# Optimization experiments

Measured on AMD Instinct MI355X. Metric: run time of the kernel, lower is better.

## Reference

```python
"""One hybrid decoder layer (DEPTH layers) with parallel head groups.

Inputs:  x   (BATCH, SEQ, D_MODEL) float32 residual stream
         mem (BATCH, MEM_LEN, D_MODEL) float32 fixed memory tokens
Output:  (BATCH, SEQ, D_MODEL)

Per layer (sandwich RMSNorm around every sub-layer):
  1. macaron half-step SwiGLU FFN (residual weight 1/2)
  2. parallel token mixing: ONE combined input projection whose columns are split into
     a chunked causal spatial-gating group (gMLP SGU, 4 channel groups) and a
     stick-breaking attention group (8 heads); each group output is RMS-normalised,
     concatenated, and sent through ONE output projection
  3. cross-attention (4 heads) into the memory tokens
  4. macaron half-step SwiGLU FFN (residual weight 1/2)
  5. block-final RMSNorm (Conformer-style)
"""
import jax, jax.numpy as jnp
from jax import lax

D_MODEL = 1024
BATCH = 4
SEQ = 4096
DEPTH = 1

MEM_LEN = 256
MIX_WIDTH = D_MODEL
SGU_WIDTH = MIX_WIDTH // 2
SGU_GROUPS = 4
SGU_GROUP_DIM = SGU_WIDTH // SGU_GROUPS
CHUNK = 128
SB_WIDTH = MIX_WIDTH - SGU_WIDTH
SB_HEAD_DIM = 64
SB_HEADS = SB_WIDTH // SB_HEAD_DIM
Q_BLOCK = 128
XA_HEADS = 4
XA_HEAD_DIM = D_MODEL // XA_HEADS
D_FF = ((8 * D_MODEL // 3 + 127) // 128) * 128
IN_COLS = 2 * SGU_WIDTH + 3 * SB_WIDTH
EPS = 1e-6


def rmsnorm(x, g):
    xf = x.astype(jnp.float32)
    y = xf * lax.rsqrt(jnp.mean(xf * xf, axis=-1, keepdims=True) + EPS)
    return (y * g.astype(jnp.float32)).astype(x.dtype)


def swiglu(x, w_gate, w_up, w_down):
    return (jax.nn.silu(x @ w_gate) * (x @ w_up)) @ w_down


def chunked_sgu(u, v, norm_g, norm_b, w_s, b_s):
    """u, v: (B, S, G, Dg). Returns u * (W_s^causal LN(v) + b) within 128-position chunks."""
    B, S, G, Dg = v.shape
    vf = v.astype(jnp.float32)
    mu = jnp.mean(vf, axis=-1, keepdims=True)
    var = jnp.mean((vf - mu) ** 2, axis=-1, keepdims=True)
    vn = ((vf - mu) * lax.rsqrt(var + EPS) * norm_g.astype(jnp.float32)
          + norm_b.astype(jnp.float32)).astype(v.dtype)
    vc = vn.reshape(B, S // CHUNK, CHUNK, G, Dg)
    causal = jnp.tril(jnp.ones((CHUNK, CHUNK), dtype=bool))
    w = jnp.where(causal[None], w_s, jnp.zeros_like(w_s)).astype(v.dtype)
    mixed = jnp.einsum('gts,bcsgd->bctgd', w, vc) + b_s.T.astype(v.dtype)[None, None, :, :, None]
    return u * mixed.reshape(B, S, G, Dg)


def stick_breaking_attention(q, k, v):
    """q, k, v: (B, H, S, Dh). A[t,s] = sigmoid(z_ts) * prod_{s<j<t} (1 - sigmoid(z_tj)), s < t."""
    B, H, S, Dh = q.shape
    scale = Dh ** -0.5
    outs = []
    for blk in range(S // Q_BLOCK):
        t0 = blk * Q_BLOCK
        t1 = t0 + Q_BLOCK
        qb = q[:, :, t0:t1]
        kb = k[:, :, :t1]
        vb = v[:, :, :t1]
        z = jnp.einsum('bhtd,bhsd->bhts', qb, kb,
                       preferred_element_type=jnp.float32) * scale
        t_idx = t0 + jnp.arange(Q_BLOCK)[:, None]
        s_idx = jnp.arange(t1)[None, :]
        strict = s_idx < t_idx
        log_beta = jax.nn.log_sigmoid(z)
        log_1m = jnp.where(strict, jax.nn.log_sigmoid(-z), 0.0)
        suffix = lax.cumsum(log_1m, axis=log_1m.ndim - 1, reverse=True) - log_1m
        a = jnp.where(strict, jnp.exp(log_beta + suffix), 0.0)
        outs.append(jnp.einsum('bhts,bhsd->bhtd', a.astype(v.dtype), vb))
    return jnp.concatenate(outs, axis=2)


def memory_cross_attention(x, memn, w_q, w_kv, w_o):
    B, S, D = x.shape
    M = memn.shape[1]
    q = (x @ w_q).reshape(B, S, XA_HEADS, XA_HEAD_DIM)
    kv = (memn @ w_kv).reshape(B, M, 2, XA_HEADS, XA_HEAD_DIM)
    k, v = kv[:, :, 0], kv[:, :, 1]
    logits = jnp.einsum('bshd,bmhd->bhsm', q, k,
                        preferred_element_type=jnp.float32) * (XA_HEAD_DIM ** -0.5)
    p = jax.nn.softmax(logits, axis=-1).astype(v.dtype)
    o = jnp.einsum('bhsm,bmhd->bshd', p, v).reshape(B, S, XA_HEADS * XA_HEAD_DIM)
    return o @ w_o


def setup_inputs(seed: int = 0) -> dict:
    key = jax.random.key(seed)
    ks = iter(jax.random.split(key, 40))
    L, D, F = DEPTH, D_MODEL, D_FF

    def nrm(shape, scale):
        return jax.random.normal(next(ks), shape, jnp.float32) * scale

    def gain(shape):
        return 1.0 + nrm(shape, 0.02)

    return {
        "x": nrm((BATCH, SEQ, D), 1.0),
        "mem": nrm((BATCH, MEM_LEN, D), 1.0),
        "ffn1_pre_g": gain((L, D)),
        "ffn1_post_g": gain((L, D)),
        "ffn1_w_gate": nrm((L, D, F), D ** -0.5),
        "ffn1_w_up": nrm((L, D, F), D ** -0.5),
        "ffn1_w_down": nrm((L, F, D), F ** -0.5),
        "mix_pre_g": gain((L, D)),
        "mix_post_g": gain((L, D)),
        "w_in": nrm((L, D, IN_COLS), D ** -0.5),
        "sgu_norm_g": gain((L, SGU_GROUPS, SGU_GROUP_DIM)),
        "sgu_norm_b": nrm((L, SGU_GROUPS, SGU_GROUP_DIM), 0.02),
        "sgu_w_s": nrm((L, SGU_GROUPS, CHUNK, CHUNK), CHUNK ** -0.5),
        "sgu_b_s": 1.0 + nrm((L, SGU_GROUPS, CHUNK), 0.02),
        "sgu_out_g": gain((L, SGU_WIDTH)),
        "sb_out_g": gain((L, SB_WIDTH)),
        "w_out": nrm((L, MIX_WIDTH, D), MIX_WIDTH ** -0.5),
        "xa_pre_g": gain((L, D)),
        "xa_post_g": gain((L, D)),
        "mem_norm_g": gain((L, D)),
        "xa_w_q": nrm((L, D, XA_HEADS * XA_HEAD_DIM), D ** -0.5),
        "xa_w_kv": nrm((L, D, 2 * XA_HEADS * XA_HEAD_DIM), D ** -0.5),
        "xa_w_o": nrm((L, XA_HEADS * XA_HEAD_DIM, D), (XA_HEADS * XA_HEAD_DIM) ** -0.5),
        "ffn2_pre_g": gain((L, D)),
        "ffn2_post_g": gain((L, D)),
        "ffn2_w_gate": nrm((L, D, F), D ** -0.5),
        "ffn2_w_up": nrm((L, D, F), D ** -0.5),
        "ffn2_w_down": nrm((L, F, D), F ** -0.5),
        "final_norm_g": gain((L, D)),
    }


def reference(x, mem, ffn1_pre_g, ffn1_post_g, ffn1_w_gate, ffn1_w_up, ffn1_w_down,
              mix_pre_g, mix_post_g, w_in, sgu_norm_g, sgu_norm_b, sgu_w_s, sgu_b_s,
              sgu_out_g, sb_out_g, w_out, xa_pre_g, xa_post_g, mem_norm_g, xa_w_q,
              xa_w_kv, xa_w_o, ffn2_pre_g, ffn2_post_g, ffn2_w_gate, ffn2_w_up,
              ffn2_w_down, final_norm_g):
    B, S, D = x.shape
    splits = [SGU_WIDTH, 2 * SGU_WIDTH, 2 * SGU_WIDTH + SB_WIDTH,
              2 * SGU_WIDTH + 2 * SB_WIDTH]
    h = x
    for l in range(DEPTH):
        f = swiglu(rmsnorm(h, ffn1_pre_g[l]), ffn1_w_gate[l], ffn1_w_up[l], ffn1_w_down[l])
        h = h + 0.5 * rmsnorm(f, ffn1_post_g[l])

        n = rmsnorm(h, mix_pre_g[l])
        proj = n @ w_in[l]
        u, vg, q, k, vs = jnp.split(proj, splits, axis=-1)
        u = jax.nn.gelu(u).reshape(B, S, SGU_GROUPS, SGU_GROUP_DIM)
        vg = jax.nn.gelu(vg).reshape(B, S, SGU_GROUPS, SGU_GROUP_DIM)
        out_a = chunked_sgu(u, vg, sgu_norm_g[l], sgu_norm_b[l],
                            sgu_w_s[l], sgu_b_s[l]).reshape(B, S, SGU_WIDTH)

        def heads(t):
            return t.reshape(B, S, SB_HEADS, SB_HEAD_DIM).transpose(0, 2, 1, 3)
        out_b = stick_breaking_attention(heads(q), heads(k), heads(vs))
        out_b = out_b.transpose(0, 2, 1, 3).reshape(B, S, SB_WIDTH)

        merged = jnp.concatenate([rmsnorm(out_a, sgu_out_g[l]),
                                  rmsnorm(out_b, sb_out_g[l])], axis=-1)
        h = h + rmsnorm(merged @ w_out[l], mix_post_g[l])

        c = memory_cross_attention(rmsnorm(h, xa_pre_g[l]), rmsnorm(mem, mem_norm_g[l]),
                                   xa_w_q[l], xa_w_kv[l], xa_w_o[l])
        h = h + rmsnorm(c, xa_post_g[l])

        f = swiglu(rmsnorm(h, ffn2_pre_g[l]), ffn2_w_gate[l], ffn2_w_up[l], ffn2_w_down[l])
        h = h + 0.5 * rmsnorm(f, ffn2_post_g[l])

        h = rmsnorm(h, final_norm_g[l])
    return h
```

## Files before the change

kernel.hip:

```cpp
#include <hip/hip_runtime.h>
#include <hip/hip_cooperative_groups.h>
#include <cstdio>
#include <cstdint>
namespace cg = cooperative_groups;
namespace pg8 {
#define PG8_LAS __attribute__((address_space(3)))
typedef unsigned short bf16_t;
typedef short bf16x8 __attribute__((ext_vector_type(8)));
typedef float f32x4 __attribute__((ext_vector_type(4)));
typedef unsigned u32x4 __attribute__((ext_vector_type(4)));
constexpr int BM = 256, BK = 64, HALF = 128, HTB = HALF * BK * 2  , STAGE_BYTES = 8 * HTB, NXCD = 8, WGM = 8;

__host__ __device__ __forceinline__ int lds_byte(int r, int c) { const int st = (r >> 4) * 2 + (c >> 5), rr = r & 15, cc = c & 31, ob = rr * 64 + cc * 2; return st * 1024 + (ob ^ (((ob >> 9) & 1) << 5)); }
__host__ __device__ __forceinline__ void stage_rc(int b, int& R, int& C) { const int st = b / 1024, sb = b % 1024, swz = sb ^ (((sb >> 9) & 1) << 5); R = (st >> 1) * 16 + swz / 64; C = (st & 1) * 32 + (swz % 64) / 2; }
__host__ __device__ __forceinline__ int perm32(int rho) { const int n = rho >> 4, i = rho & 15; return 8 * (i >> 2) + 4 * n + (i & 3); }

struct Unit { int pm, pn; };
struct Gemm { const bf16_t* A; const bf16_t* Bt; int M, N, K; };

struct StaticOrder {
    int nM, nN, nwg, G, c;
    __host__ __device__ void init(int M, int N, int G_, int c_) { nM = M / BM; nN = N / BM; nwg = nM * nN; G = G_; c = c_; }
    __host__ __device__ bool next(int i, Unit& u) const {
        const long L = (long)i * G + c; if (L >= nwg) return false;
        int wgid = (int)L; { const int q = nwg / NXCD, r = nwg % NXCD, xcd = wgid % NXCD, off = wgid / NXCD; wgid = (xcd < r ? xcd * (q + 1) : r * (q + 1) + (xcd - r) * q) + off; }
        const int nig = WGM * nN, gid = wgid / nig, fm = gid * WGM, gsz = (nM - fm) < WGM ? (nM - fm) : WGM;
        u.pm = fm + ((wgid % nig) % gsz); u.pn = (wgid % nig) / gsz; return true;
    }
    __device__ __forceinline__ void a_ready(const Unit&) const {}
    __device__ __forceinline__ void done(const Unit&) const {}
};

__device__ __forceinline__ unsigned cvt_pk_bf16(float lo, float hi) { unsigned r; asm volatile("v_cvt_pk_bf16_f32 %0, %1, %2" : "=v"(r) : "v"(lo), "v"(hi)); return r; }
typedef float f32x2 __attribute__((ext_vector_type(2)));
__device__ __forceinline__ float sigmoid_l2(float t) { return __builtin_amdgcn_rcpf(1.0f + __builtin_amdgcn_exp2f(-t)); }
__device__ __forceinline__ float silu_f(float g) { return g * sigmoid_l2(g * 1.4426950408889634f); }
__device__ __forceinline__ float gelu_tanh_f(float x) { const float u = x + 0.044715f * x * x * x; return x * sigmoid_l2(u * (2.0f * 0.7978845608028654f * 1.4426950408889634f)); }

struct EpiF32 {
    static constexpr bool PERM = false, AFTER_DRAIN = false;
    float* C; int ldc;
    __device__ __forceinline__ void operator()(const f32x4 (&acc)[2][2][4][2], const Unit& u, int wr, int wc, int fr, int fq) const {
        const int row0 = u.pm * BM + wr * 64 + fr, col0 = u.pn * BM + wc * 32 + 4 * fq;
#pragma unroll
        for (int ai = 0; ai < 2; ++ai)
#pragma unroll
            for (int m = 0; m < 4; ++m) { float* rowp = C + (size_t)(row0 + ai * HALF + m * 16) * ldc + col0;
#pragma unroll
                for (int bj = 0; bj < 2; ++bj)
#pragma unroll
                    for (int n = 0; n < 2; ++n) *(f32x4*)(rowp + bj * HALF + n * 16) = acc[ai][bj][m][n]; }
    }
};
struct EpiBf16P {
    static constexpr bool PERM = true, AFTER_DRAIN = false;
    bf16_t* O; int ldc; int split_cols; size_t split_stride; int n_gelu;
    __device__ __forceinline__ void operator()(const f32x4 (&acc)[2][2][4][2], const Unit& u, int wr, int wc, int fr, int fq) const {
        const int row0 = u.pm * BM + wr * 64 + fr; int colt = u.pn * BM; bf16_t* base = O; bool act = false;
        if (split_cols) { const int t = colt / split_cols; base += (size_t)t * split_stride; colt -= t * split_cols; act = t < n_gelu; }
        const int col0 = colt + wc * 32 + 8 * fq;
#pragma unroll
        for (int ai = 0; ai < 2; ++ai)
#pragma unroll
            for (int m = 0; m < 4; ++m) { bf16_t* rowp = base + (size_t)(row0 + ai * HALF + m * 16) * ldc + col0;
#pragma unroll
                for (int bj = 0; bj < 2; ++bj) { f32x4 v0 = acc[ai][bj][m][0], v1 = acc[ai][bj][m][1];
                    if (act) {
#pragma unroll
                        for (int j = 0; j < 4; ++j) { v0[j] = gelu_tanh_f(v0[j]); v1[j] = gelu_tanh_f(v1[j]); } }
                    u32x4 w; w.x = cvt_pk_bf16(v0[0], v0[1]); w.y = cvt_pk_bf16(v0[2], v0[3]); w.z = cvt_pk_bf16(v1[0], v1[1]); w.w = cvt_pk_bf16(v1[2], v1[3]);
                    *(u32x4*)(rowp + bj * HALF) = w; } }
    }
};
struct EpiSwiGLU {
    static constexpr bool PERM = true, AFTER_DRAIN = false;
    bf16_t* H; int ldh;
    __device__ __forceinline__ void operator()(const f32x4 (&acc)[2][2][4][2], const Unit& u, int wr, int wc, int fr, int fq) const {
        const int row0 = u.pm * BM + wr * 64 + fr, col0 = u.pn * HALF + wc * 32 + 8 * fq;
#pragma unroll
        for (int ai = 0; ai < 2; ++ai)
#pragma unroll
            for (int m = 0; m < 4; ++m) { bf16_t* rowp = H + (size_t)(row0 + ai * HALF + m * 16) * ldh + col0;
                f32x4 h0, h1;
#pragma unroll
                for (int j = 0; j < 4; ++j) { h0[j] = silu_f(acc[ai][0][m][0][j]) * acc[ai][1][m][0][j]; h1[j] = silu_f(acc[ai][0][m][1][j]) * acc[ai][1][m][1][j]; }
                u32x4 w; w.x = cvt_pk_bf16(h0[0], h0[1]); w.y = cvt_pk_bf16(h0[2], h0[3]); w.z = cvt_pk_bf16(h1[0], h1[1]); w.w = cvt_pk_bf16(h1[2], h1[3]);
                *(u32x4*)rowp = w; }
    }
};
template <class Epi, class Sched, bool ALIGN_EPI = false, bool SP2 = false>
__device__ __forceinline__ void gemm_phase(PG8_LAS unsigned char* lds, const Gemm g, const Sched& S, const Epi& E) {
// ... 109 lines not shown
#undef PG8_LDB
#undef PG8_MMA
#undef PG8_WAIT_V
#undef PG8_WAIT_L
#undef PG8_BAR
#undef PG8_SCHED
}
}
#ifndef PG8_SP2
#define PG8_SP2 true
#endif
#ifndef PG8_ALIGN
#define PG8_ALIGN true
#endif
#ifndef MK_PER_PHASE
#define MK_PER_PHASE 0
#endif

constexpr int NWAVES = 8;
constexpr int BATCH = 4, SEQ = 4096, D = 1024, FF = 2816, T = BATCH * SEQ, MEMLEN = 256, TM = BATCH * MEMLEN;
constexpr float EPS = 1e-6f;
constexpr float LOG2E = 1.4426950408889634f;
enum { I_X = 0, I_MEM, I_F1PRE, I_F1POST, I_F1WG, I_F1WU, I_F1WD, I_MIXPRE, I_MIXPOST, I_WIN, I_SGU_NG, I_SGU_NB, I_SGU_WS, I_SGU_BS, I_SGU_OG, I_SB_OG, I_WOUT,
       I_XAPRE, I_XAPOST, I_MEMG, I_XAWQ, I_XAWKV, I_XAWO, I_F2PRE, I_F2POST, I_F2WG, I_F2WU, I_F2WD, I_FINAL, N_IN };
constexpr size_t MiB = 1u << 20;
constexpr size_t WS_CTL = 0, CTL_ZERO_BYTES = 16384;
constexpr size_t WS_WGU1 = 2 * MiB, WS_WD1 = 13 * MiB, WS_WIN = 18 * MiB + 512 * 1024, WS_WOUT = 23 * MiB + 512 * 1024, WS_WQ = 25 * MiB + 512 * 1024,
                 WS_WKV = 27 * MiB + 512 * 1024, WS_WO = 31 * MiB + 512 * 1024, WS_WGU2 = 33 * MiB + 512 * 1024, WS_WD2 = 44 * MiB + 512 * 1024;
constexpr size_t WS_MEMN = 50 * MiB, WS_KMEM = 52 * MiB, WS_VMT = 54 * MiB;
constexpr size_t WS_XN = 56 * MiB;
constexpr size_t WS_HB = 88 * MiB;
constexpr size_t WS_U = 88 * MiB, WS_VG = 104 * MiB, WS_Q = 120 * MiB, WS_KK = 136 * MiB, WS_VT = 152 * MiB;
constexpr size_t WS_QX = 88 * MiB, WS_OC = 120 * MiB;
constexpr size_t WS_F = 176 * MiB, WS_END = 240 * MiB;
static_assert(WS_WGU1 + (size_t)2 * FF * D * 2 <= WS_WD1 && WS_WD1 + (size_t)D * FF * 2 <= WS_WIN && WS_WIN + (size_t)2560 * D * 2 <= WS_WOUT && WS_WGU2 + (size_t)2 * FF * D * 2 <= WS_WD2 && WS_WD2 + (size_t)D * FF * 2 <= WS_MEMN, "ws map");
static_assert(WS_HB + (size_t)T * FF * 2 <= WS_F, "ws map");

constexpr int LDS_BYTES = 147456;
constexpr int RING_BYTES = 131072;

#define GAS __attribute__((address_space(1)))
#define LAS __attribute__((address_space(3)))
typedef unsigned short bf16;
typedef unsigned v4u __attribute__((ext_vector_type(4)));
typedef unsigned v2u __attribute__((ext_vector_type(2)));
typedef float f32x4 __attribute__((ext_vector_type(4)));
typedef float f32x16 __attribute__((ext_vector_type(16)));
typedef short bf16x8 __attribute__((ext_vector_type(8)));
typedef short s16x4 __attribute__((ext_vector_type(4)));
typedef __bf16 bf16x2_t __attribute__((ext_vector_type(2)));
typedef float f32x2_t __attribute__((ext_vector_type(2)));
#define LDS_WAIT() asm volatile("s_waitcnt lgkmcnt(0)" ::: "memory")
#define MFMA32(a, b, c) __builtin_amdgcn_mfma_f32_32x32x16_bf16((a), (b), (c), 0, 0, 0)
#define MFMA16(a, b, c) __builtin_amdgcn_mfma_f32_16x16x32_bf16((a), (b), (c), 0, 0, 0)
__device__ __forceinline__ unsigned f2bf(float f) { unsigned u = __builtin_bit_cast(unsigned, f); return (u + 0x7fffu + ((u >> 16) & 1u)) >> 16; }
__device__ __forceinline__ unsigned pk2(float lo, float hi) { return f2bf(lo) | (f2bf(hi) << 16); }
__device__ __forceinline__ unsigned cvtpk(float lo, float hi) { f32x2_t v = {lo, hi}; bf16x2_t b = __builtin_convertvector(v, bf16x2_t); return __builtin_bit_cast(unsigned, b); }
__device__ __forceinline__ float bflo(unsigned w) { return __builtin_bit_cast(float, w << 16); }
__device__ __forceinline__ float bfhi(unsigned w) { return __builtin_bit_cast(float, w & 0xffff0000u); }
__device__ __forceinline__ float wave_sum(float v) {
#pragma unroll
    for (int o = 1; o < 64; o <<= 1) v += __shfl_xor(v, o);
    return v;
}
__device__ __forceinline__ int crow(int r, int hi) { return (r & 3) + 8 * (r >> 2) + 4 * hi; }

__device__ __forceinline__ void transpose_item(const float* W, int K, int N, bf16* WT, int k0, int n0, int dst_row0, LAS float* scr, int lane) {
#pragma unroll 8
    for (int i = 0; i < 32; ++i) { const int kk = 2 * i + (lane >> 5); scr[kk * 33 + (lane & 31)] = W[(size_t)(k0 + kk) * N + n0 + (lane & 31)]; }
// ... 190 lines not shown
                v4u w; w.x = cvtpk(a[8 * ks], a[8 * ks + 1]); w.y = cvtpk(a[8 * ks + 2], a[8 * ks + 3]); w.z = cvtpk(a[8 * ks + 4], a[8 * ks + 5]); w.w = cvtpk(a[8 * ks + 6], a[8 * ks + 7]);
                const bf16x8 pf = __builtin_bit_cast(bf16x8, w);
#pragma unroll
                for (int dt = 0; dt < 2; ++dt) o[qg][dt] = MFMA32(vf[dt][ks], pf, o[qg][dt]);
            }
            if (!diag && __all(run < SB_THR)) done[qg] = true;
        }
        if (done[0] && done[1]) break;
    }
#pragma unroll
    for (int qg = 0; qg < 2; ++qg) { float s = 0.f;
#pragma unroll
        for (int dt = 0; dt < 2; ++dt)
#pragma unroll
            for (int r = 0; r < 16; ++r) s += o[qg][dt][r] * o[qg][dt][r];
        s += __shfl_xor(s, 32);
        if (hi == 0) red[h * 64 + 32 * qg + j] = s; }
    __syncthreads();
#pragma unroll
    for (int qg = 0; qg < 2; ++qg) { float tot = 0.f;
#pragma unroll
        for (int hh = 0; hh < 8; ++hh) tot += red[hh * 64 + 32 * qg + j];
        const float rb = 1.0f / sqrtf(tot * (1.0f / 512.0f) + EPS);
        bf16* orow = merged + (tb + q0 + 32 * qg + j) * 1024 + 512 + h * 64;
#pragma unroll
        for (int dt = 0; dt < 2; ++dt)
#pragma unroll
            for (int g = 0; g < 4; ++g) { const int d0 = dt * 32 + 8 * g + 4 * hi; const f32x4 gv = *(const f32x4*)(gb + h * 64 + d0);
                v2u w; w.x = cvtpk(o[qg][dt][4 * g] * rb * gv.x, o[qg][dt][4 * g + 1] * rb * gv.y); w.y = cvtpk(o[qg][dt][4 * g + 2] * rb * gv.z, o[qg][dt][4 * g + 3] * rb * gv.w);
                *(v2u*)(orow + d0) = w; } }
    __syncthreads();
}

__device__ __forceinline__ void sgu_unit(const bf16* U, const bf16* VG, const float* ng, const float* nb, const float* Ws, const float* bs, const float* og, bf16* merged,
                                         LAS unsigned char* lds, int unit, int tid) {
    const int b = unit >> 6, rem = unit & 63, c = rem >> 1, th = rem & 1;
    const size_t tok0 = (size_t)b * SEQ + (size_t)c * 128;
    const int slen = 64 * (th + 1);
    LAS float* Vn = (LAS float*)lds;
    LAS float* Wt = (LAS float*)(lds + 128 * 132 * 4);
    const int dq = tid & 31, tq = tid >> 5, wave = tid >> 6;
    float ssq[4] = {0.f, 0.f, 0.f, 0.f};
#pragma unroll 1
    for (int g = 0; g < 4; ++g) {
        __syncthreads();
        {
            const int s = tid >> 2, qd = tid & 3;
            if (s < slen) {
                const v4u* p = (const v4u*)(VG + (tok0 + s) * 512 + g * 128 + 32 * qd);
                float x[32];
#pragma unroll
                for (int i = 0; i < 4; ++i) { const v4u w = p[i]; x[8 * i] = bflo(w.x); x[8 * i + 1] = bfhi(w.x); x[8 * i + 2] = bflo(w.y); x[8 * i + 3] = bfhi(w.y);
                    x[8 * i + 4] = bflo(w.z); x[8 * i + 5] = bfhi(w.z); x[8 * i + 6] = bflo(w.w); x[8 * i + 7] = bfhi(w.w); }
                float sm = 0.f;
#pragma unroll
                for (int i = 0; i < 32; ++i) sm += x[i];
                sm += __shfl_xor(sm, 1); sm += __shfl_xor(sm, 2);
                const float mu = sm * (1.0f / 128.0f); float vs = 0.f;
#pragma unroll
                for (int i = 0; i < 32; ++i) { x[i] -= mu; vs += x[i] * x[i]; }
                vs += __shfl_xor(vs, 1); vs += __shfl_xor(vs, 2);
                const float rstd = 1.0f / sqrtf(vs * (1.0f / 128.0f) + EPS);
                const f32x4* gp = (const f32x4*)(ng + g * 128 + 32 * qd); const f32x4* bp = (const f32x4*)(nb + g * 128 + 32 * qd);
#pragma unroll
                for (int i = 0; i < 8; ++i) { const f32x4 gv = gp[i], bv = bp[i]; f32x4 y;
                    y.x = x[4 * i] * rstd * gv.x + bv.x; y.y = x[4 * i + 1] * rstd * gv.y + bv.y; y.z = x[4 * i + 2] * rstd * gv.z + bv.z; y.w = x[4 * i + 3] * rstd * gv.w + bv.w;
                    *(LAS f32x4*)(Vn + s * 132 + 32 * qd + 4 * i) = y; }
            }
        }
        {
            const int nq = slen >> 2;
            for (int idx = tid; idx < 64 * nq; idx += 512) { const int tl = idx & 63, quad = idx >> 6, s0 = 4 * quad, t = 64 * th + tl;
                const f32x4 w = *(const f32x4*)(Ws + (size_t)g * 128 * 128 + (size_t)t * 128 + s0);
                Wt[(s0 + 0) * 68 + tl] = (s0 + 0 <= t) ? w.x : 0.f; Wt[(s0 + 1) * 68 + tl] = (s0 + 1 <= t) ? w.y : 0.f;
                Wt[(s0 + 2) * 68 + tl] = (s0 + 2 <= t) ? w.z : 0.f; Wt[(s0 + 3) * 68 + tl] = (s0 + 3 <= t) ? w.w : 0.f; }
        }
        __syncthreads();
        float m[4][4];
#pragma unroll
        for (int ti = 0; ti < 4; ++ti)
#pragma unroll
            for (int di = 0; di < 4; ++di) m[ti][di] = 0.f;
        const int send = 64 * th + 8 * wave + 8;
        for (int s = 0; s < send; ++s) { const f32x4 wv = *(const LAS f32x4*)(Wt + s * 68 + 4 * tq); const f32x4 vv = *(const LAS f32x4*)(Vn + s * 132 + 4 * dq);
#pragma unroll
            for (int ti = 0; ti < 4; ++ti)
#pragma unroll
                for (int di = 0; di < 4; ++di) m[ti][di] += wv[ti] * vv[di]; }
#pragma unroll
        for (int ti = 0; ti < 4; ++ti) { const int t = 64 * th + 4 * tq + ti; const float bias = bs[g * 128 + t];
            const v2u uw = *(const v2u*)(U + (tok0 + t) * 512 + g * 128 + 4 * dq);
            const float o0 = bflo(uw.x) * (m[ti][0] + bias), o1 = bfhi(uw.x) * (m[ti][1] + bias), o2 = bflo(uw.y) * (m[ti][2] + bias), o3 = bfhi(uw.y) * (m[ti][3] + bias);
            ssq[ti] += (o0 * o0 + o1 * o1) + (o2 * o2 + o3 * o3);
            v2u w; w.x = cvtpk(o0, o1); w.y = cvtpk(o2, o3);
            *(v2u*)(merged + (tok0 + t) * 1024 + g * 128 + 4 * dq) = w; }
    }
    __threadfence();
#pragma unroll
    for (int ti = 0; ti < 4; ++ti) { float s = ssq[ti];
#pragma unroll
        for (int of = 1; of < 32; of <<= 1) s += __shfl_xor(s, of);
        const float rn = 1.0f / sqrtf(s * (1.0f / 512.0f) + EPS);
        const int t = 64 * th + 4 * tq + ti; bf16* orow = merged + (tok0 + t) * 1024;
#pragma unroll 1
        for (int g = 0; g < 4; ++g) { const f32x4 gv = *(const f32x4*)(og + g * 128 + 4 * dq);
            const v2u r = *(const v2u*)(orow + g * 128 + 4 * dq);
            v2u w; w.x = cvtpk(bflo(r.x) * rn * gv.x, bfhi(r.x) * rn * gv.y); w.y = cvtpk(bflo(r.y) * rn * gv.z, bfhi(r.y) * rn * gv.w);
            *(v2u*)(orow + g * 128 + 4 * dq) = w; } }
    __syncthreads();
}

__device__ __forceinline__ void xa_unit(const bf16* Qx, const bf16* Km, const bf16* VmT, bf16* Oc, LAS unsigned char* lds, int unit, int tid, int wave, int lane) {
    const int b = unit >> 7, h = (unit >> 5) & 3, qt = unit & 31, fr = lane & 15, fq = lane >> 4;
    const size_t tok = (size_t)b * SEQ + (size_t)qt * 128 + wave * 16 + fr;
    LAS unsigned char* Kl = lds;
    LAS unsigned char* Vl = lds + 33792;
    bf16x8 qf[8];
#pragma unroll
    for (int kk = 0; kk < 8; ++kk) qf[kk] = *(const bf16x8*)(Qx + tok * 1024 + h * 256 + 32 * kk + 8 * fq);
    f32x4 s[16];
#pragma unroll
    for (int i = 0; i < 16; ++i) s[i] = (f32x4){0.f, 0.f, 0.f, 0.f};
#pragma unroll
    for (int c = 0; c < 4; ++c) {
        __syncthreads();
#pragma unroll
        for (int i = 0; i < 4; ++i) { const int idx = tid + 512 * i, row = idx >> 5, piece = idx & 31;
            const v4u val = *(const v4u*)(Km + (size_t)(b * MEMLEN + c * 64 + row) * 1024 + h * 256 + piece * 8);
            *(LAS v4u*)(Kl + row * 528 + piece * 16) = val; }
        __syncthreads();
#pragma unroll
        for (int mt = 0; mt < 4; ++mt)
#pragma unroll
            for (int kk = 0; kk < 8; ++kk) { const bf16x8 a = *(const LAS bf16x8*)(Kl + (mt * 16 + fr) * 528 + (32 * kk + 8 * fq) * 2);
                s[c * 4 + mt] = MFMA16(a, qf[kk], s[c * 4 + mt]); }
    }
    float mx = -3.0e38f;
#pragma unroll
    for (int i = 0; i < 16; ++i) mx = __builtin_fmaxf(mx, __builtin_fmaxf(__builtin_fmaxf(s[i].x, s[i].y), __builtin_fmaxf(s[i].z, s[i].w)));
    mx = __builtin_fmaxf(mx, __shfl_xor(mx, 16)); mx = __builtin_fmaxf(mx, __shfl_xor(mx, 32));
    const float c2 = 0.0625f * LOG2E; float sum = 0.f;
#pragma unroll
// ... 13 lines not shown
        __syncthreads();
#pragma unroll
        for (int i = 0; i < 4; ++i) { const int idx = tid + 512 * i, row = idx >> 3, piece = idx & 7;
            const v4u val = *(const v4u*)(VmT + (size_t)(h * 256 + row) * TM + b * MEMLEN + c * 64 + piece * 8);
            *(LAS v4u*)(Vl + row * 144 + piece * 16) = val; }
        __syncthreads();
#pragma unroll
        for (int s2 = 0; s2 < 2; ++s2)
#pragma unroll
            for (int dt = 0; dt < 16; ++dt) { const LAS unsigned char* vp = Vl + (dt * 16 + fr) * 144 + (32 * s2 + 4 * fq) * 2;
                const s16x4 lo = *(const LAS s16x4*)vp, h4 = *(const LAS s16x4*)(vp + 32);
                const bf16x8 a = (bf16x8){lo[0], lo[1], lo[2], lo[3], h4[0], h4[1], h4[2], h4[3]};
                o[dt] = MFMA16(a, pf[2 * c + s2], o[dt]); }
    }
    bf16* orow = Oc + tok * 1024 + h * 256;
#pragma unroll
    for (int dt = 0; dt < 16; ++dt) { v2u w; w.x = cvtpk(o[dt].x * inv, o[dt].y * inv); w.y = cvtpk(o[dt].z * inv, o[dt].w * inv); *(v2u*)(orow + dt * 16 + 4 * fq) = w; }
}
struct Args { const float* in[N_IN]; float* out; unsigned char* ws; int ph_lo, ph_hi; };
static_assert(sizeof(Args) == N_IN * 8 + 8 + 8 + 8, "Args has no padding bytes");
constexpr int N_PHASES = 15;

__global__ void __launch_bounds__(NWAVES * 64, 2) fwd_megakernel(Args args) {
    extern __shared__ __attribute__((aligned(16))) unsigned char lds_raw[];
    LAS unsigned char* lds = (LAS unsigned char*)lds_raw;
    const int tid = threadIdx.x, lane = tid & 63, wave = __builtin_amdgcn_readfirstlane(tid >> 6);
    const int G = gridDim.x, bx = blockIdx.x;
    const int gw = bx * NWAVES + wave, ngw = G * NWAVES;
    unsigned char* ws = args.ws;
    bf16* Wgu1 = (bf16*)(ws + WS_WGU1); bf16* Wd1 = (bf16*)(ws + WS_WD1); bf16* Win = (bf16*)(ws + WS_WIN); bf16* Wout = (bf16*)(ws + WS_WOUT); bf16* Wq = (bf16*)(ws + WS_WQ);
    bf16* Wkv = (bf16*)(ws + WS_WKV); bf16* Wo = (bf16*)(ws + WS_WO); bf16* Wgu2 = (bf16*)(ws + WS_WGU2); bf16* Wd2 = (bf16*)(ws + WS_WD2);
    bf16* MEMN = (bf16*)(ws + WS_MEMN); bf16* KMEM = (bf16*)(ws + WS_KMEM); bf16* VMT = (bf16*)(ws + WS_VMT);
    bf16* XN = (bf16*)(ws + WS_XN); bf16* HB = (bf16*)(ws + WS_HB);
    bf16* UB = (bf16*)(ws + WS_U); bf16* VGB = (bf16*)(ws + WS_VG); bf16* QB = (bf16*)(ws + WS_Q); bf16* KB = (bf16*)(ws + WS_KK); bf16* VTB = (bf16*)(ws + WS_VT);
    bf16* QX = (bf16*)(ws + WS_QX); bf16* OC = (bf16*)(ws + WS_OC);
    float* FB = (float*)(ws + WS_F); float* HA = args.out;
    const int lo = args.ph_lo, hi = args.ph_hi;
    volatile LAS unsigned* MISC = (volatile LAS unsigned*)(lds + RING_BYTES + 320);
    if (tid < 64) MISC[tid] = 0u;
    __syncthreads();
    XcdBarrier bar; bar.bar = (unsigned*)(ws + WS_CTL); bar.x = 0; bar.st = nullptr;
    if (hi - lo > 1) {
        cg::this_grid().sync();
        bar = xcd_barrier_post((unsigned*)(ws + WS_CTL), MISC + 8);
    }
#define IN(k) (lo <= (k) && (k) < hi)
#define SEAM(k) do { if (lo <= (k) && (k) + 1 < hi) xcd_barrier(bar); } while (0)
#define GEMM(EPI, g, S, E) pg8::gemm_phase<EPI, pg8::StaticOrder, PG8_ALIGN, PG8_SP2>(lds, g, S, E)

    if (IN(0)) {
        LAS float* scr = (LAS float*)(lds + wave * 16384);
        constexpr int I_GU = (D / 64) * (FF / 32), I_DN = (FF / 64) * (D / 32), I_IN = (D / 64) * (2560 / 32), I_SQ = (D / 64) * (D / 32), I_KV = (D / 64) * (2048 / 32);
        constexpr int NITEMS = 4 * I_GU + 2 * I_DN + I_IN + 3 * I_SQ + I_KV;
        for (int it = gw; it < NITEMS; it += ngw) {
            int r = it;
            if (r < I_GU) { transpose_mat(args.in[I_F1WG], D, FF, Wgu1, 1, r, scr, lane); continue; } r -= I_GU;
            if (r < I_GU) { transpose_mat(args.in[I_F1WU], D, FF, Wgu1, 2, r, scr, lane); continue; } r -= I_GU;
            if (r < I_DN) { transpose_mat(args.in[I_F1WD], FF, D, Wd1, 0, r, scr, lane); continue; } r -= I_DN;
            if (r < I_IN) { transpose_mat(args.in[I_WIN], D, 2560, Win, 0, r, scr, lane); continue; } r -= I_IN;
            if (r < I_SQ) { transpose_mat(args.in[I_WOUT], D, D, Wout, 0, r, scr, lane); continue; } r -= I_SQ;
            if (r < I_SQ) { transpose_mat(args.in[I_XAWQ], D, D, Wq, 0, r, scr, lane); continue; } r -= I_SQ;
            if (r < I_KV) { transpose_mat(args.in[I_XAWKV], D, 2048, Wkv, 0, r, scr, lane); continue; } r -= I_KV;
            if (r < I_SQ) { transpose_mat(args.in[I_XAWO], D, D, Wo, 0, r, scr, lane); continue; } r -= I_SQ;
            if (r < I_GU) { transpose_mat(args.in[I_F2WG], D, FF, Wgu2, 1, r, scr, lane); continue; } r -= I_GU;
            if (r < I_GU) { transpose_mat(args.in[I_F2WU], D, FF, Wgu2, 2, r, scr, lane); continue; } r -= I_GU;
            transpose_mat(args.in[I_F2WD], FF, D, Wd2, 0, r, scr, lane);
        }
        rows_norm_bf16(args.in[I_X], args.in[I_F1PRE], XN, T, gw, ngw, lane);
        rows_norm_bf16(args.in[I_MEM], args.in[I_MEMG], MEMN, TM, gw, ngw, lane);
    }
    SEAM(0);
    if (IN(1)) {
        { pg8::Gemm g{XN, Wgu1, T, 2 * FF, D}; pg8::StaticOrder S; S.init(T, 2 * FF, G, bx); pg8::EpiSwiGLU E{HB, FF}; GEMM(pg8::EpiSwiGLU, g, S, E); }
        const int sb = (G == 256) ? bx - 128 : bx;
        { pg8::Gemm g{MEMN, Wkv, TM, 1024, D}; pg8::StaticOrder S; S.init(TM, 1024, G, (sb >= 0 && sb < 16) ? sb : (1 << 20)); pg8::EpiBf16P E{KMEM, 1024, 0, 0, 0}; GEMM(pg8::EpiBf16P, g, S, E); }
        { pg8::Gemm g{Wkv + (size_t)1024 * D, MEMN, 1024, TM, D}; pg8::StaticOrder S; S.init(1024, TM, G, (sb >= 16 && sb < 32) ? sb - 16 : (1 << 20)); pg8::EpiBf16P E{VMT, TM, 0, 0, 0}; GEMM(pg8::EpiBf16P, g, S, E); }
    }
    SEAM(1);
    if (IN(2)) { pg8::Gemm g{HB, Wd1, T, D, FF}; pg8::StaticOrder S; S.init(T, D, G, bx); pg8::EpiF32 E{FB, D}; GEMM(pg8::EpiF32, g, S, E); }
    SEAM(2);
    if (IN(3)) rows_resid<false>(args.in[I_X], FB, 0.5f, args.in[I_F1POST], args.in[I_MIXPRE], HA, XN, gw, ngw, lane);
    SEAM(3);
    if (IN(4)) {
        { pg8::Gemm g{XN, Win, T, 2048, D}; pg8::StaticOrder S; S.init(T, 2048, G, bx); pg8::EpiBf16P E{UB, 512, 512, (size_t)(WS_VG - WS_U) / 2, 2}; GEMM(pg8::EpiBf16P, g, S, E); }
        { pg8::Gemm g{Win + (size_t)2048 * D, XN, 512, T, D}; pg8::StaticOrder S; S.init(512, T, G, bx); pg8::EpiBf16P E{VTB, T, 0, 0, 0}; GEMM(pg8::EpiBf16P, g, S, E); }
    }
    SEAM(4);
    if (IN(5)) {
        for (int u = bx; u < 256; u += G) sb_unit(QB, KB, VTB, args.in[I_SB_OG], XN, (LAS float*)lds, u, wave, lane);
        for (int u = bx; u < 256; u += G) sgu_unit(UB, VGB, args.in[I_SGU_NG], args.in[I_SGU_NB], args.in[I_SGU_WS], args.in[I_SGU_BS], args.in[I_SGU_OG], XN, lds, u, tid);
    }
    SEAM(5);
    if (IN(6)) { pg8::Gemm g{XN, Wout, T, D, D}; pg8::StaticOrder S; S.init(T, D, G, bx); pg8::EpiF32 E{FB, D}; GEMM(pg8::EpiF32, g, S, E); }
    SEAM(6);
    if (IN(7)) rows_resid<false>(HA, FB, 1.0f, args.in[I_MIXPOST], args.in[I_XAPRE], HA, XN, gw, ngw, lane);
    SEAM(7);
    if (IN(8)) { pg8::Gemm g{XN, Wq, T, D, D}; pg8::StaticOrder S; S.init(T, D, G, bx); pg8::EpiBf16P E{QX, D, 0, 0, 0}; GEMM(pg8::EpiBf16P, g, S, E); }
    SEAM(8);
    if (IN(9)) { for (int u = bx; u < 512; u += G) xa_unit(QX, KMEM, VMT, OC, lds, u, tid, wave, lane); }
    SEAM(9);
    if (IN(10)) { pg8::Gemm g{OC, Wo, T, D, D}; pg8::StaticOrder S; S.init(T, D, G, bx); pg8::EpiF32 E{FB, D}; GEMM(pg8::EpiF32, g, S, E); }
    SEAM(10);
    if (IN(11)) rows_resid<false>(HA, FB, 1.0f, args.in[I_XAPOST], args.in[I_F2PRE], HA, XN, gw, ngw, lane);
    SEAM(11);
    if (IN(12)) { pg8::Gemm g{XN, Wgu2, T, 2 * FF, D}; pg8::StaticOrder S; S.init(T, 2 * FF, G, bx); pg8::EpiSwiGLU E{HB, FF}; GEMM(pg8::EpiSwiGLU, g, S, E); }
    SEAM(12);
    if (IN(13)) { pg8::Gemm g{HB, Wd2, T, D, FF}; pg8::StaticOrder S; S.init(T, D, G, bx); pg8::EpiF32 E{FB, D}; GEMM(pg8::EpiF32, g, S, E); }
    SEAM(13);
    if (IN(14)) rows_resid<true>(HA, FB, 0.5f, args.in[I_F2POST], args.in[I_FINAL], HA, nullptr, gw, ngw, lane);
#undef IN
#undef SEAM
#undef GEMM
}

extern "C" void kernel_launch(void* const* d_in, const int* in_sizes, int n_in, void* d_out, int out_size, void* d_ws, size_t ws_size, hipStream_t stream) {
    static int grid = 0;
    if (grid == 0) {
        if (n_in != N_IN || out_size != T * D || ws_size < WS_END) { fprintf(stderr, "kernel_launch: unexpected problem (n_in %d out %d ws %zu); nothing launched\n", n_in, out_size, ws_size); grid = -1; return; }
        int dev = 0, cus = 0, per_cu = 0;
        hipGetDevice(&dev); hipDeviceGetAttribute(&cus, hipDeviceAttributeMultiprocessorCount, dev);
        if (hipFuncSetAttribute((const void*)fwd_megakernel, hipFuncAttributeMaxDynamicSharedMemorySize, LDS_BYTES) != hipSuccess) { fprintf(stderr, "kernel_launch: hipFuncSetAttribute failed\n"); grid = -1; return; }
        if (hipOccupancyMaxActiveBlocksPerMultiprocessor(&per_cu, (const void*)fwd_megakernel, NWAVES * 64, LDS_BYTES) != hipSuccess || per_cu < 1) { fprintf(stderr, "kernel_launch: occupancy query says %d\n", per_cu); per_cu = 1; }
        (void)hipGetLastError();
        grid = cus * per_cu; if (grid > 256) grid = 256;
        fprintf(stderr, "kernel_launch: grid %d (cus %d, per_cu %d)\n", grid, cus, per_cu);
    }
    if (grid < 0) return;
    if (hipMemsetAsync((char*)d_ws + WS_CTL, 0, CTL_ZERO_BYTES, stream) != hipSuccess) { fprintf(stderr, "kernel_launch: memset failed\n"); return; }
    Args a{};
    for (int i = 0; i < N_IN; ++i) a.in[i] = (const float*)d_in[i];
    a.out = (float*)d_out; a.ws = (unsigned char*)d_ws;
#if MK_PER_PHASE
    for (int p = 0; p < N_PHASES; ++p) { a.ph_lo = p; a.ph_hi = p + 1; hipLaunchKernelGGL(fwd_megakernel, dim3(grid), dim3(NWAVES * 64), LDS_BYTES, stream, a); }
#else
// ... 7 lines not shown
```

Measured before the change: 1.147 ms.

## Rewrite chunked SGU token mixing as MFMA with LayerNorm folded into weights

The SGU phase no longer normalises V into LDS and runs a scalar FMA loop. The input projection phase gains an extra GEMM that writes a transposed, GELU-activated copy of the gate half (VGT). The SGU unit then computes only per-token mean and rstd, folds rstd into bf16-rounded causal weights, and runs 32x32 MFMAs over the transposed V. Mean and bias are corrected afterwards with c1/c2 terms, and outputs are stashed in LDS for the group RMSNorm. This costs an extra 512xT projection GEMM, 8 MiB of workspace, and bf16 precision on the mixing weights, in exchange for tensor-core throughput and fewer barriers. A PROBE_PHASE repeat macro is also added, but it is off by default.

```diff
diff --git a/kernel.hip b/kernel.hip
--- a/kernel.hip
+++ b/kernel.hip
@@ -56,7 +56,7 @@
     static constexpr bool PERM = true, AFTER_DRAIN = false;
     bf16_t* O; int ldc; int split_cols; size_t split_stride; int n_gelu;
     __device__ __forceinline__ void operator()(const f32x4 (&acc)[2][2][4][2], const Unit& u, int wr, int wc, int fr, int fq) const {
-        const int row0 = u.pm * BM + wr * 64 + fr; int colt = u.pn * BM; bf16_t* base = O; bool act = false;
+        const int row0 = u.pm * BM + wr * 64 + fr; int colt = u.pn * BM; bf16_t* base = O; bool act = (split_cols == 0 && n_gelu > 0);
         if (split_cols) { const int t = colt / split_cols; base += (size_t)t * split_stride; colt -= t * split_cols; act = t < n_gelu; }
         const int col0 = colt + wc * 32 + 8 * fq;
 #pragma unroll
@@ -232,9 +232,10 @@
 constexpr size_t WS_HB = 88 * MiB;
 constexpr size_t WS_U = 88 * MiB, WS_VG = 104 * MiB, WS_Q = 120 * MiB, WS_KK = 136 * MiB, WS_VT = 152 * MiB;
 constexpr size_t WS_QX = 88 * MiB, WS_OC = 120 * MiB;
-constexpr size_t WS_F = 176 * MiB, WS_END = 240 * MiB;
+constexpr size_t WS_VGT = 168 * MiB;
+constexpr size_t WS_F = 184 * MiB, WS_END = 248 * MiB;
 static_assert(WS_WGU1 + (size_t)2 * FF * D * 2 <= WS_WD1 && WS_WD1 + (size_t)D * FF * 2 <= WS_WIN && WS_WIN + (size_t)2560 * D * 2 <= WS_WOUT && WS_WGU2 + (size_t)2 * FF * D * 2 <= WS_WD2 && WS_WD2 + (size_t)D * FF * 2 <= WS_MEMN, "ws map");
-static_assert(WS_HB + (size_t)T * FF * 2 <= WS_F, "ws map");
+static_assert(WS_HB + (size_t)T * FF * 2 <= WS_F && WS_VGT + (size_t)512 * T * 2 <= WS_F, "ws map");
 
 constexpr int LDS_BYTES = 147456;
 constexpr int RING_BYTES = 131072;
@@ -491,25 +492,30 @@
     __syncthreads();
 }
 
-__device__ __forceinline__ void sgu_unit(const bf16* U, const bf16* VG, const float* ng, const float* nb, const float* Ws, const float* bs, const float* og, bf16* merged,
-                                         LAS unsigned char* lds, int unit, int tid) {
-    const int b = unit >> 6, rem = unit & 63, c = rem >> 1, th = rem & 1;
+template <int TH>
+__device__ __forceinline__ void sgu_unit(const bf16* __restrict__ U, const bf16* __restrict__ VG, const bf16* __restrict__ VGT, const float* __restrict__ ng, const float* __restrict__ nb,
+                                         const float* __restrict__ Ws, const float* __restrict__ bs, const float* __restrict__ og, bf16* merged,
+                                         LAS unsigned char* lds, int bc, int tid, int wave, int lane) {
+    constexpr int NKS = 4 * (TH + 1), SLEN = 64 * (TH + 1);
+    const int b = bc >> 5, c = bc & 31;
     const size_t tok0 = (size_t)b * SEQ + (size_t)c * 128;
-    const int slen = 64 * (th + 1);
-    LAS float* Vn = (LAS float*)lds;
-    LAS float* Wt = (LAS float*)(lds + 128 * 132 * 4);
-    const int dq = tid & 31, tq = tid >> 5, wave = tid >> 6;
-    float ssq[4] = {0.f, 0.f, 0.f, 0.f};
-#pragma unroll 1
-    for (int g = 0; g < 4; ++g) {
-        __syncthreads();
-        {
-            const int s = tid >> 2, qd = tid & 3;
-            if (s < slen) {
-                const v4u* p = (const v4u*)(VG + (tok0 + s) * 512 + g * 128 + 32 * qd);
+    LAS f32x2_t* st = (LAS f32x2_t*)lds;
+    LAS float* red = (LAS float*)(lds + 4096);
+    LAS v2u* stash = (LAS v2u*)(lds + 8192);
+    __syncthreads();
+    {
+        const int s = tid >> 2, qd = tid & 3;
+        if (s < SLEN) {
+            v4u raw[4][4];
+#pragma unroll
+            for (int g = 0; g < 4; ++g) { const v4u* p = (const v4u*)(VG + (tok0 + s) * 512 + g * 128 + 32 * qd);
+#pragma unroll
+                for (int i = 0; i < 4; ++i) raw[g][i] = p[i]; }
+#pragma unroll
+            for (int g = 0; g < 4; ++g) {
                 float x[32];
 #pragma unroll
-                for (int i = 0; i < 4; ++i) { const v4u w = p[i]; x[8 * i] = bflo(w.x); x[8 * i + 1] = bfhi(w.x); x[8 * i + 2] = bflo(w.y); x[8 * i + 3] = bfhi(w.y);
+                for (int i = 0; i < 4; ++i) { const v4u w = raw[g][i]; x[8 * i] = bflo(w.x); x[8 * i + 1] = bfhi(w.x); x[8 * i + 2] = bflo(w.y); x[8 * i + 3] = bfhi(w.y);
                     x[8 * i + 4] = bflo(w.z); x[8 * i + 5] = bfhi(w.z); x[8 * i + 6] = bflo(w.w); x[8 * i + 7] = bfhi(w.w); }
                 float sm = 0.f;
 #pragma unroll
@@ -517,56 +523,69 @@
                 sm += __shfl_xor(sm, 1); sm += __shfl_xor(sm, 2);
                 const float mu = sm * (1.0f / 128.0f); float vs = 0.f;
 #pragma unroll
-                for (int i = 0; i < 32; ++i) { x[i] -= mu; vs += x[i] * x[i]; }
+                for (int i = 0; i < 32; ++i) { const float dlt = x[i] - mu; vs += dlt * dlt; }
                 vs += __shfl_xor(vs, 1); vs += __shfl_xor(vs, 2);
                 const float rstd = 1.0f / sqrtf(vs * (1.0f / 128.0f) + EPS);
-                const f32x4* gp = (const f32x4*)(ng + g * 128 + 32 * qd); const f32x4* bp = (const f32x4*)(nb + g * 128 + 32 * qd);
-#pragma unroll
-                for (int i = 0; i < 8; ++i) { const f32x4 gv = gp[i], bv = bp[i]; f32x4 y;
-                    y.x = x[4 * i] * rstd * gv.x + bv.x; y.y = x[4 * i + 1] * rstd * gv.y + bv.y; y.z = x[4 * i + 2] * rstd * gv.z + bv.z; y.w = x[4 * i + 3] * rstd * gv.w + bv.w;
-                    *(LAS f32x4*)(Vn + s * 132 + 32 * qd + 4 * i) = y; }
+                if (qd == 0) st[g * 128 + s] = (f32x2_t){mu, rstd};
             }
         }
-        {
-            const int nq = slen >> 2;
-            for (int idx = tid; idx < 64 * nq; idx += 512) { const int tl = idx & 63, quad = idx >> 6, s0 = 4 * quad, t = 64 * th + tl;
-                const f32x4 w = *(const f32x4*)(Ws + (size_t)g * 128 * 128 + (size_t)t * 128 + s0);
-                Wt[(s0 + 0) * 68 + tl] = (s0 + 0 <= t) ? w.x : 0.f; Wt[(s0 + 1) * 68 + tl] = (s0 + 1 <= t) ? w.y : 0.f;
-                Wt[(s0 + 2) * 68 + tl] = (s0 + 2 <= t) ? w.z : 0.f; Wt[(s0 + 3) * 68 + tl] = (s0 + 3 <= t) ? w.w : 0.f; }
+    }
+    __syncthreads();
+    const int tl = 32 * (wave & 1) + (lane & 31), dq = wave >> 1, j = lane & 31, hi = lane >> 5;
+    const int t = 64 * TH + tl;
+    float ssq = 0.f;
+#pragma unroll 1
+    for (int g = 0; g < 4; ++g) {
+        const float* wrow = Ws + (size_t)g * 128 * 128 + (size_t)t * 128 + 8 * hi;
+        const bf16* vgt = VGT + (size_t)(g * 128 + 32 * dq + j) * T + tok0 + 8 * hi;
+        f32x4 wv[NKS][2]; bf16x8 af[NKS];
+#pragma unroll
+        for (int ks = 0; ks < NKS; ++ks) { wv[ks][0] = *(const f32x4*)(wrow + 16 * ks); wv[ks][1] = *(const f32x4*)(wrow + 16 * ks + 4); af[ks] = *(const bf16x8*)(vgt + 16 * ks); }
+        const float bias = bs[g * 128 + t];
+        const bf16* urow = U + (tok0 + t) * 512 + g * 128 + 32 * dq;
+        v2u uw[4]; f32x4 gv[4], bv[4];
+#pragma unroll
+        for (int q = 0; q < 4; ++q) { const int d0 = 8 * q + 4 * hi; uw[q] = *(const v2u*)(urow + d0); gv[q] = *(const f32x4*)(ng + g * 128 + 32 * dq + d0); bv[q] = *(const f32x4*)(nb + g * 128 + 32 * dq + d0); }
+        f32x16 acc;
+#pragma unroll
+        for (int r = 0; r < 16; ++r) acc[r] = 0.f;
+        float c1 = 0.f, c2 = 0.f;
+#pragma unroll
+        for (int ks = 0; ks < NKS; ++ks) {
+            const int s0 = 16 * ks + 8 * hi;
+            const float wf[8] = {wv[ks][0].x, wv[ks][0].y, wv[ks][0].z, wv[ks][0].w, wv[ks][1].x, wv[ks][1].y, wv[ks][1].z, wv[ks][1].w};
+            float wp[8];
+#pragma unroll
+            for (int e = 0; e < 8; ++e) { const f32x2_t ms = st[g * 128 + s0 + e]; const float w = (s0 + e <= t) ? wf[e] : 0.f;
+                const float wr = __builtin_bit_cast(float, f2bf(w * ms.y) << 16);
+                wp[e] = wr; c1 += wr * ms.x; c2 += w; }
+            v4u bw; bw.x = cvtpk(wp[0], wp[1]); bw.y = cvtpk(wp[2], wp[3]); bw.z = cvtpk(wp[4], wp[5]); bw.w = cvtpk(wp[6], wp[7]);
+            acc = MFMA32(af[ks], __builtin_bit_cast(bf16x8, bw), acc);
         }
-        __syncthreads();
-        float m[4][4];
-#pragma unroll
-        for (int ti = 0; ti < 4; ++ti)
-#pragma unroll
-            for (int di = 0; di < 4; ++di) m[ti][di] = 0.f;
-        const int send = 64 * th + 8 * wave + 8;
-        for (int s = 0; s < send; ++s) { const f32x4 wv = *(const LAS f32x4*)(Wt + s * 68 + 4 * tq); const f32x4 vv = *(const LAS f32x4*)(Vn + s * 132 + 4 * dq);
-#pragma unroll
-            for (int ti = 0; ti < 4; ++ti)
-#pragma unroll
-                for (int di = 0; di < 4; ++di) m[ti][di] += wv[ti] * vv[di]; }
-#pragma unroll
-        for (int ti = 0; ti < 4; ++ti) { const int t = 64 * th + 4 * tq + ti; const float bias = bs[g * 128 + t];
-            const v2u uw = *(const v2u*)(U + (tok0 + t) * 512 + g * 128 + 4 * dq);
-            const float o0 = bflo(uw.x) * (m[ti][0] + bias), o1 = bfhi(uw.x) * (m[ti][1] + bias), o2 = bflo(uw.y) * (m[ti][2] + bias), o3 = bfhi(uw.y) * (m[ti][3] + bias);
-            ssq[ti] += (o0 * o0 + o1 * o1) + (o2 * o2 + o3 * o3);
+        c1 += __shfl_xor(c1, 32); c2 += __shfl_xor(c2, 32);
+#pragma unroll
+        for (int q = 0; q < 4; ++q) {
+            const float o0 = bflo(uw[q].x) * (gv[q].x * (acc[4 * q] - c1) + bv[q].x * c2 + bias), o1 = bfhi(uw[q].x) * (gv[q].y * (acc[4 * q + 1] - c1) + bv[q].y * c2 + bias);
+            const float o2 = bflo(uw[q].y) * (gv[q].z * (acc[4 * q + 2] - c1) + bv[q].z * c2 + bias), o3 = bfhi(uw[q].y) * (gv[q].w * (acc[4 * q + 3] - c1) + bv[q].w * c2 + bias);
+            ssq += (o0 * o0 + o1 * o1) + (o2 * o2 + o3 * o3);
             v2u w; w.x = cvtpk(o0, o1); w.y = cvtpk(o2, o3);
-            *(v2u*)(merged + (tok0 + t) * 1024 + g * 128 + 4 * dq) = w; }
-    }
-    __threadfence();
-#pragma unroll
-    for (int ti = 0; ti < 4; ++ti) { float s = ssq[ti];
-#pragma unroll
-        for (int of = 1; of < 32; of <<= 1) s += __shfl_xor(s, of);
-        const float rn = 1.0f / sqrtf(s * (1.0f / 512.0f) + EPS);
-        const int t = 64 * th + 4 * tq + ti; bf16* orow = merged + (tok0 + t) * 1024;
-#pragma unroll 1
-        for (int g = 0; g < 4; ++g) { const f32x4 gv = *(const f32x4*)(og + g * 128 + 4 * dq);
-            const v2u r = *(const v2u*)(orow + g * 128 + 4 * dq);
-            v2u w; w.x = cvtpk(bflo(r.x) * rn * gv.x, bfhi(r.x) * rn * gv.y); w.y = cvtpk(bflo(r.y) * rn * gv.z, bfhi(r.y) * rn * gv.w);
-            *(v2u*)(orow + g * 128 + 4 * dq) = w; } }
+            stash[(g * 4 + q) * 512 + tid] = w; }
+    }
+    ssq += __shfl_xor(ssq, 32);
+    if (hi == 0) red[dq * 64 + tl] = ssq;
     __syncthreads();
+    const float rn = 1.0f / sqrtf(((red[tl] + red[64 + tl]) + (red[128 + tl] + red[192 + tl])) * (1.0f / 512.0f) + EPS);
+    {   v2u r[4][4];
+#pragma unroll
+        for (int g = 0; g < 4; ++g)
+#pragma unroll
+            for (int q = 0; q < 4; ++q) r[g][q] = stash[(g * 4 + q) * 512 + tid];
+#pragma unroll
+        for (int g = 0; g < 4; ++g)
+#pragma unroll
+            for (int q = 0; q < 4; ++q) { const int d0 = 8 * q + 4 * hi; const f32x4 gq = *(const f32x4*)(og + g * 128 + 32 * dq + d0);
+                v2u w; w.x = cvtpk(bflo(r[g][q].x) * rn * gq.x, bfhi(r[g][q].x) * rn * gq.y); w.y = cvtpk(bflo(r[g][q].y) * rn * gq.z, bfhi(r[g][q].y) * rn * gq.w);
+                *(v2u*)(merged + (tok0 + t) * 1024 + g * 128 + 32 * dq + d0) = w; } }
 }
 
 __device__ __forceinline__ void xa_unit(const bf16* Qx, const bf16* Km, const bf16* VmT, bf16* Oc, LAS unsigned char* lds, int unit, int tid, int wave, int lane) {
@@ -646,7 +665,7 @@
     bf16* Wkv = (bf16*)(ws + WS_WKV); bf16* Wo = (bf16*)(ws + WS_WO); bf16* Wgu2 = (bf16*)(ws + WS_WGU2); bf16* Wd2 = (bf16*)(ws + WS_WD2);
     bf16* MEMN = (bf16*)(ws + WS_MEMN); bf16* KMEM = (bf16*)(ws + WS_KMEM); bf16* VMT = (bf16*)(ws + WS_VMT);
     bf16* XN = (bf16*)(ws + WS_XN); bf16* HB = (bf16*)(ws + WS_HB);
-    bf16* UB = (bf16*)(ws + WS_U); bf16* VGB = (bf16*)(ws + WS_VG); bf16* QB = (bf16*)(ws + WS_Q); bf16* KB = (bf16*)(ws + WS_KK); bf16* VTB = (bf16*)(ws + WS_VT);
+    bf16* UB = (bf16*)(ws + WS_U); bf16* VGB = (bf16*)(ws + WS_VG); bf16* QB = (bf16*)(ws + WS_Q); bf16* KB = (bf16*)(ws + WS_KK); bf16* VTB = (bf16*)(ws + WS_VT); bf16* VGT = (bf16*)(ws + WS_VGT);
     bf16* QX = (bf16*)(ws + WS_QX); bf16* OC = (bf16*)(ws + WS_OC);
     float* FB = (float*)(ws + WS_F); float* HA = args.out;
     const int lo = args.ph_lo, hi = args.ph_hi;
@@ -660,9 +679,13 @@
     }
 #define IN(k) (lo <= (k) && (k) < hi)
 #define SEAM(k) do { if (lo <= (k) && (k) + 1 < hi) xcd_barrier(bar); } while (0)
+#ifndef PROBE_PHASE
+#define PROBE_PHASE (-1)
+#endif
+#define REP(k) for (int rep_ = 0; rep_ < ((k) == PROBE_PHASE ? 2 : 1); ++rep_)
 #define GEMM(EPI, g, S, E) pg8::gemm_phase<EPI, pg8::StaticOrder, PG8_ALIGN, PG8_SP2>(lds, g, S, E)
 
-    if (IN(0)) {
+    if (IN(0)) REP(0) {
         LAS float* scr = (LAS float*)(lds + wave * 16384);
         constexpr int I_GU = (D / 64) * (FF / 32), I_DN = (FF / 64) * (D / 32), I_IN = (D / 64) * (2560 / 32), I_SQ = (D / 64) * (D / 32), I_KV = (D / 64) * (2048 / 32);
         constexpr int NITEMS = 4 * I_GU + 2 * I_DN + I_IN + 3 * I_SQ + I_KV;
@@ -684,36 +707,39 @@
         rows_norm_bf16(args.in[I_MEM], args.in[I_MEMG], MEMN, TM, gw, ngw, lane);
     }
     SEAM(0);
-    if (IN(1)) {
+    if (IN(1)) REP(1) {
         { pg8::Gemm g{XN, Wgu1, T, 2 * FF, D}; pg8::StaticOrder S; S.init(T, 2 * FF, G, bx); pg8::EpiSwiGLU E{HB, FF}; GEMM(pg8::EpiSwiGLU, g, S, E); }
         const int sb = (G == 256) ? bx - 128 : bx;
         { pg8::Gemm g{MEMN, Wkv, TM, 1024, D}; pg8::StaticOrder S; S.init(TM, 1024, G, (sb >= 0 && sb < 16) ? sb : (1 << 20)); pg8::EpiBf16P E{KMEM, 1024, 0, 0, 0}; GEMM(pg8::EpiBf16P, g, S, E); }
         { pg8::Gemm g{Wkv + (size_t)1024 * D, MEMN, 1024, TM, D}; pg8::StaticOrder S; S.init(1024, TM, G, (sb >= 16 && sb < 32) ? sb - 16 : (1 << 20)); pg8::EpiBf16P E{VMT, TM, 0, 0, 0}; GEMM(pg8::EpiBf16P, g, S, E); }
     }
     SEAM(1);
-    if (IN(2)) { pg8::Gemm g{HB, Wd1, T, D, FF}; pg8::StaticOrder S; S.init(T, D, G, bx); pg8::EpiF32 E{FB, D}; GEMM(pg8::EpiF32, g, S, E); }
+    if (IN(2)) REP(2) { pg8::Gemm g{HB, Wd1, T, D, FF}; pg8::StaticOrder S; S.init(T, D, G, bx); pg8::EpiF32 E{FB, D}; GEMM(pg8::EpiF32, g, S, E); }
     SEAM(2);
-    if (IN(3)) rows_resid<false>(args.in[I_X], FB, 0.5f, args.in[I_F1POST], args.in[I_MIXPRE], HA, XN, gw, ngw, lane);
+    if (IN(3)) REP(3) rows_resid<false>(args.in[I_X], FB, 0.5f, args.in[I_F1POST], args.in[I_MIXPRE], HA, XN, gw, ngw, lane);
     SEAM(3);
-    if (IN(4)) {
+    if (IN(4)) REP(4) {
         { pg8::Gemm g{XN, Win, T, 2048, D}; pg8::StaticOrder S; S.init(T, 2048, G, bx); pg8::EpiBf16P E{UB, 512, 512, (size_t)(WS_VG - WS_U) / 2, 2}; GEMM(pg8::EpiBf16P, g, S, E); }
         { pg8::Gemm g{Win + (size_t)2048 * D, XN, 512, T, D}; pg8::StaticOrder S; S.init(512, T, G, bx); pg8::EpiBf16P E{VTB, T, 0, 0, 0}; GEMM(pg8::EpiBf16P, g, S, E); }
+        { pg8::Gemm g{Win + (size_t)512 * D, XN, 512, T, D}; pg8::StaticOrder S; S.init(512, T, G, (bx + 128) % G); pg8::EpiBf16P E{VGT, T, 0, 0, 1}; GEMM(pg8::EpiBf16P, g, S, E); }
     }
     SEAM(4);
     if (IN(5)) {
-        for (int u = bx; u < 256; u += G) sb_unit(QB, KB, VTB, args.in[I_SB_OG], XN, (LAS float*)lds, u, wave, lane);
-        for (int u = bx; u < 256; u += G) sgu_unit(UB, VGB, args.in[I_SGU_NG], args.in[I_SGU_NB], args.in[I_SGU_WS], args.in[I_SGU_BS], args.in[I_SGU_OG], XN, lds, u, tid);
+        REP(50) for (int u = bx; u < 256; u += G) sb_unit(QB, KB, VTB, args.in[I_SB_OG], XN, (LAS float*)lds, u, wave, lane);
+        REP(51) for (int u = bx; u < 256; u += G) {
+            if (u < 128) sgu_unit<1>(UB, VGB, VGT, args.in[I_SGU_NG], args.in[I_SGU_NB], args.in[I_SGU_WS], args.in[I_SGU_BS], args.in[I_SGU_OG], XN, lds, u, tid, wave, lane);
+            else sgu_unit<0>(UB, VGB, VGT, args.in[I_SGU_NG], args.in[I_SGU_NB], args.in[I_SGU_WS], args.in[I_SGU_BS], args.in[I_SGU_OG], XN, lds, u - 128, tid, wave, lane); }
     }
     SEAM(5);
-    if (IN(6)) { pg8::Gemm g{XN, Wout, T, D, D}; pg8::StaticOrder S; S.init(T, D, G, bx); pg8::EpiF32 E{FB, D}; GEMM(pg8::EpiF32, g, S, E); }
+    if (IN(6)) REP(6) { pg8::Gemm g{XN, Wout, T, D, D}; pg8::StaticOrder S; S.init(T, D, G, bx); pg8::EpiF32 E{FB, D}; GEMM(pg8::EpiF32, g, S, E); }
     SEAM(6);
     if (IN(7)) rows_resid<false>(HA, FB, 1.0f, args.in[I_MIXPOST], args.in[I_XAPRE], HA, XN, gw, ngw, lane);
     SEAM(7);
-    if (IN(8)) { pg8::Gemm g{XN, Wq, T, D, D}; pg8::StaticOrder S; S.init(T, D, G, bx); pg8::EpiBf16P E{QX, D, 0, 0, 0}; GEMM(pg8::EpiBf16P, g, S, E); }
+    if (IN(8)) REP(8) { pg8::Gemm g{XN, Wq, T, D, D}; pg8::StaticOrder S; S.init(T, D, G, bx); pg8::EpiBf16P E{QX, D, 0, 0, 0}; GEMM(pg8::EpiBf16P, g, S, E); }
     SEAM(8);
-    if (IN(9)) { for (int u = bx; u < 512; u += G) xa_unit(QX, KMEM, VMT, OC, lds, u, tid, wave, lane); }
+    if (IN(9)) REP(9) { for (int u = bx; u < 512; u += G) xa_unit(QX, KMEM, VMT, OC, lds, u, tid, wave, lane); }
     SEAM(9);
-    if (IN(10)) { pg8::Gemm g{OC, Wo, T, D, D}; pg8::StaticOrder S; S.init(T, D, G, bx); pg8::EpiF32 E{FB, D}; GEMM(pg8::EpiF32, g, S, E); }
+    if (IN(10)) REP(10) { pg8::Gemm g{OC, Wo, T, D, D}; pg8::StaticOrder S; S.init(T, D, G, bx); pg8::EpiF32 E{FB, D}; GEMM(pg8::EpiF32, g, S, E); }
     SEAM(10);
     if (IN(11)) rows_resid<false>(HA, FB, 1.0f, args.in[I_XAPOST], args.in[I_F2PRE], HA, XN, gw, ngw, lane);
     SEAM(11);
```

Measured after the change: 1.072 ms. -6.5%, faster.
